# Performance work log

Measured on AMD Instinct MI355X. Metric: run time of the kernel, lower is better.

## Reference

```python
"""Hybrid bidirectional encoder trunk of DEPTH layers with parallel head groups (Hymba-style).

Each layer: x <- x + W_out( concat[ RMSNorm_A(A(h)) * silu(g_A), RMSNorm_B(B(h)) * silu(g_B) ] ),
with h = RMSNorm(x) and all q/k/v/gate columns from ONE combined input projection of h.
  A: grouped-query attention, per-head RMS-normalised q/k, 2-D axial rotary positions
     (row = t // GRID_W, col = t % GRID_W), dense bidirectional, swept in 128-query blocks.
  B: LongNet-style dilated sliding-window attention, centred (window, dilation) patterns
     (128,1), (512,4), (2048,16), keys gathered by stride, ALiBi distance penalty, the three
     pattern outputs merged per position weighted by their softmax denominators.
Final RMSNorm.
Inputs: x (BATCH, SEQ, D_MODEL) float32 plus stacked per-layer weights.
Output: (BATCH, SEQ, D_MODEL).
"""
import jax, jax.numpy as jnp
from jax import lax
import numpy as np

D_MODEL = 2048
BATCH = 2
SEQ = 8192
DEPTH = 4

HEAD_DIM = 128
A_HEADS = 8
A_KV_HEADS = 2
A_GROUP = A_HEADS // A_KV_HEADS
B_HEADS = 8
D_A = A_HEADS * HEAD_DIM
D_B = B_HEADS * HEAD_DIM
KV_DIM = A_KV_HEADS * HEAD_DIM
D_MIX = D_A + D_B
D_IN = 2 * D_A + 2 * KV_DIM + 4 * D_B
GRID_W = 64
AXIS_DIM = HEAD_DIM // 2
ROPE_THETA = 10000.0
Q_BLOCK = 128
DILATED_PATTERNS = ((128, 1), (512, 4), (2048, 16))
MAX_REACH = 1024
ALIBI_SLOPES = (2.0 ** -np.arange(1, B_HEADS + 1)).astype(np.float32)
SCALE = HEAD_DIM ** -0.5
EPS = 1e-6
NEG_INF = -1e30


def rms_norm(x, w):
    xf = x.astype(jnp.float32)
    y = xf * lax.rsqrt(jnp.mean(xf * xf, axis=-1, keepdims=True) + EPS)
    return (y * w.astype(jnp.float32)).astype(x.dtype)


def axial_rope_tables(T):
    rows = T // GRID_W
    row = jnp.broadcast_to(jnp.arange(rows, dtype=jnp.float32)[:, None], (rows, GRID_W)).reshape(-1)
    col = jnp.broadcast_to(jnp.arange(GRID_W, dtype=jnp.float32)[None, :], (rows, GRID_W)).reshape(-1)
    inv_freq = ROPE_THETA ** (-jnp.arange(0, AXIS_DIM, 2, dtype=jnp.float32) / AXIS_DIM)
    ang_r = row[:, None] * inv_freq[None, :]
    ang_c = col[:, None] * inv_freq[None, :]
    return (jnp.cos(ang_r), jnp.sin(ang_r), jnp.cos(ang_c), jnp.sin(ang_c))


def rotate_axis(x, cos, sin):
    x1, x2 = jnp.split(x, 2, axis=-1)
    return jnp.concatenate([x1 * cos - x2 * sin, x1 * sin + x2 * cos], axis=-1)


def apply_axial_rope(x, tables):
    cr, sr, cc, sc = tables
    xf = x.astype(jnp.float32)
    out = jnp.concatenate([rotate_axis(xf[..., :AXIS_DIM], cr, sr),
                           rotate_axis(xf[..., AXIS_DIM:], cc, sc)], axis=-1)
    return out.astype(x.dtype)


def axial_gqa(q, k, v, q_gain, k_gain, tables):
    B_, T = q.shape[0], q.shape[1]
    nb = T // Q_BLOCK
    q = apply_axial_rope(rms_norm(q, q_gain).transpose(0, 2, 1, 3), tables)
    k = apply_axial_rope(rms_norm(k, k_gain).transpose(0, 2, 1, 3), tables)
    v = v.transpose(0, 2, 1, 3)
    qb = jnp.moveaxis(q.reshape(B_, A_KV_HEADS, A_GROUP, nb, Q_BLOCK, HEAD_DIM), 3, 0)

    def one_block(qblk):
        s = jnp.einsum('bkgqd,bksd->bkgqs', qblk, k, preferred_element_type=jnp.float32) * SCALE
        p = jax.nn.softmax(s, axis=-1).astype(v.dtype)
        return jnp.einsum('bkgqs,bksd->bkgqd', p, v)

    o = lax.map(one_block, qb)
    o = jnp.moveaxis(o, 0, 3).reshape(B_, A_HEADS, T, HEAD_DIM)
    return o.transpose(0, 2, 1, 3).reshape(B_, T, D_A)


def dilated_attention(q, k, v):
    B_, T = q.shape[0], q.shape[1]
    nb = T // Q_BLOCK
    q = q.transpose(0, 2, 1, 3)
    pad = ((0, 0), (0, 0), (MAX_REACH, MAX_REACH), (0, 0))
    kp = jnp.pad(k.transpose(0, 2, 1, 3), pad)
    vp = jnp.pad(v.transpose(0, 2, 1, 3), pad)
    span = Q_BLOCK + 2 * MAX_REACH
    qb = jnp.moveaxis(q.reshape(B_, B_HEADS, nb, Q_BLOCK, HEAD_DIM), 2, 0)

    patterns = []
    for w, d in DILATED_PATTERNS:
        n = w // (2 * d)
        offs = (np.arange(-n, n + 1) * d).astype(np.int32)
        idx = np.arange(Q_BLOCK, dtype=np.int32)[:, None] + MAX_REACH + offs[None, :]
        bias = -ALIBI_SLOPES[:, None, None] * np.abs(offs).astype(np.float32)[None, None, :]
        patterns.append((offs, idx, bias))

    def one_block(args):
        blk, qblk = args
        t0 = blk * Q_BLOCK
        kc = lax.dynamic_slice_in_dim(kp, t0, span, axis=2)
        vc = lax.dynamic_slice_in_dim(vp, t0, span, axis=2)
        outs, lses = [], []
        for offs, idx, bias in patterns:
            kg = kc[:, :, idx, :]
            vg = vc[:, :, idx, :]
            pos = t0 + jnp.arange(Q_BLOCK)[:, None] + offs[None, :]
            valid = (pos >= 0) & (pos < T)
            s = jnp.einsum('bhqd,bhqjd->bhqj', qblk, kg, preferred_element_type=jnp.float32) * SCALE + bias
            s = jnp.where(valid, s, NEG_INF)
            lse = jax.nn.logsumexp(s, axis=-1, keepdims=True)
            p = jnp.exp(s - lse).astype(vg.dtype)
            outs.append(jnp.einsum('bhqj,bhqjd->bhqd', p, vg, preferred_element_type=jnp.float32))
            lses.append(lse)
        wts = jax.nn.softmax(jnp.stack(lses, axis=0), axis=0)
        o = jnp.sum(wts * jnp.stack(outs, axis=0), axis=0)
        return o.astype(qblk.dtype)

    o = lax.map(one_block, (jnp.arange(nb), qb))
    o = jnp.moveaxis(o, 0, 2).reshape(B_, B_HEADS, T, HEAD_DIM)
    return o.transpose(0, 2, 1, 3).reshape(B_, T, D_B)


def setup_inputs(seed: int = 0) -> dict:
    key = jax.random.key(seed)
    ks = jax.random.split(key, 9)
    f32 = jnp.float32
    x = jax.random.normal(ks[0], (BATCH, SEQ, D_MODEL), f32)
    norm_w = 1.0 + 0.02 * jax.random.normal(ks[1], (DEPTH, D_MODEL), f32)
    w_in = jax.random.normal(ks[2], (DEPTH, D_MODEL, D_IN), f32) * D_MODEL ** -0.5
    q_norm_a = 1.0 + 0.02 * jax.random.normal(ks[3], (DEPTH, HEAD_DIM), f32)
    k_norm_a = 1.0 + 0.02 * jax.random.normal(ks[4], (DEPTH, HEAD_DIM), f32)
    out_norm_a = 1.0 + 0.02 * jax.random.normal(ks[5], (DEPTH, D_A), f32)
    out_norm_b = 1.0 + 0.02 * jax.random.normal(ks[6], (DEPTH, D_B), f32)
    w_out = jax.random.normal(ks[7], (DEPTH, D_MIX, D_MODEL), f32) * D_MIX ** -0.5
    final_norm = 1.0 + 0.02 * jax.random.normal(ks[8], (D_MODEL,), f32)
    return {'x': x, 'norm_w': norm_w, 'w_in': w_in, 'q_norm_a': q_norm_a, 'k_norm_a': k_norm_a,
            'out_norm_a': out_norm_a, 'out_norm_b': out_norm_b, 'w_out': w_out, 'final_norm': final_norm}


def reference(x, norm_w, w_in, q_norm_a, k_norm_a, out_norm_a, out_norm_b, w_out, final_norm):
    B_, T, _ = x.shape
    tables = axial_rope_tables(T)
    splits = [int(s) for s in np.cumsum([D_A, KV_DIM, KV_DIM, D_A, D_B, D_B, D_B])]
    for l in range(DEPTH):
        h = rms_norm(x, norm_w[l])
        proj = h @ w_in[l]
        q_a, k_a, v_a, g_a, q_b, k_b, v_b, g_b = jnp.split(proj, splits, axis=-1)
        y_a = axial_gqa(q_a.reshape(B_, T, A_HEADS, HEAD_DIM),
                        k_a.reshape(B_, T, A_KV_HEADS, HEAD_DIM),
                        v_a.reshape(B_, T, A_KV_HEADS, HEAD_DIM),
                        q_norm_a[l], k_norm_a[l], tables)
        y_b = dilated_attention(q_b.reshape(B_, T, B_HEADS, HEAD_DIM),
                                k_b.reshape(B_, T, B_HEADS, HEAD_DIM),
                                v_b.reshape(B_, T, B_HEADS, HEAD_DIM))
        y = jnp.concatenate([rms_norm(y_a, out_norm_a[l]) * jax.nn.silu(g_a),
                             rms_norm(y_b, out_norm_b[l]) * jax.nn.silu(g_b)], axis=-1)
        x = x + y @ w_out[l]
    return rms_norm(x, final_norm)
```

## Files before the change

### kernel.hip

```cpp
#include <hip/hip_runtime.h>
#include <hip/hip_bf16.h>
#include <hip/hip_cooperative_groups.h>
#include <cstdio>
#include <cstdint>
namespace cg = cooperative_groups;

#ifndef MK_DUP
#define MK_DUP 0
#endif
#define DUPREP(k) for (int rep_ = 0; rep_ < 1 + ((MK_DUP >> (k)) & 1); ++rep_)
#ifndef MK_ONE_LAUNCH
#define MK_ONE_LAUNCH 1
#endif

constexpr int BATCH = 2, T = 8192, DM = 2048, DEPTH = 4, HD = 128, DA = 1024, DB = 1024, DIN = 6656, M = BATCH * T;
constexpr int C_QA = 0, C_KA = 1024, C_VA = 1280, C_GA = 1536, C_QB = 2560, C_KB = 3584, C_VB = 4608, C_GB = 5632;
constexpr int H_QA = 0, H_KA = 8, H_VA = 10, H_GA = 12, H_QB = 20, H_KB = 28, H_VB = 36, H_GB = 44;
constexpr float EPS = 1e-6f;
__device__ __forceinline__ int otid() { int t = threadIdx.x; asm volatile("" : "+v"(t)); return t; }

namespace pg8 {
#define PG8_LAS __attribute__((address_space(3)))
typedef unsigned short bf16_t;
typedef short bf16x8 __attribute__((ext_vector_type(8)));
typedef float f32x4 __attribute__((ext_vector_type(4)));
typedef unsigned u32x4 __attribute__((ext_vector_type(4)));
constexpr int BM = 256, BK = 64, HALF = 128, HTB = HALF * BK * 2  , STAGE_BYTES = 8 * HTB, NXCD = 8, WGM = 8;

__host__ __device__ __forceinline__ int lds_byte(int r, int c) { const int st = (r >> 4) * 2 + (c >> 5), rr = r & 15, cc = c & 31, ob = rr * 64 + cc * 2; return st * 1024 + (ob ^ (((ob >> 9) & 1) << 5)); }
__host__ __device__ __forceinline__ void stage_rc(int b, int& R, int& C) { const int st = b / 1024, sb = b % 1024, swz = sb ^ (((sb >> 9) & 1) << 5); R = (st >> 1) * 16 + swz / 64; C = (st & 1) * 32 + (swz % 64) / 2; }
__host__ __device__ __forceinline__ int perm32(int rho) { const int n = rho >> 4, i = rho & 15; return 8 * (i >> 2) + 4 * n + (i & 3); }

struct Unit { int pm, pn; };
struct Gemm { const bf16_t* A; const bf16_t* Bt; int M, N, K; };

struct StaticOrder {
    int nM, nN, nwg, G, c;
    __host__ __device__ void init(int M, int N, int G_, int c_) { nM = M / BM; nN = N / BM; nwg = nM * nN; G = G_; c = c_; }
    __host__ __device__ bool next(int i, Unit& u) const {
        const long L = (long)i * G + c; if (L >= nwg) return false;
        int wgid = (int)L; { const int q = nwg / NXCD, r = nwg % NXCD, xcd = wgid % NXCD, off = wgid / NXCD; wgid = (xcd < r ? xcd * (q + 1) : r * (q + 1) + (xcd - r) * q) + off; }
        const int nig = WGM * nN, gid = wgid / nig, fm = gid * WGM, gsz = (nM - fm) < WGM ? (nM - fm) : WGM;
        u.pm = fm + ((wgid % nig) % gsz); u.pn = (wgid % nig) / gsz; return true;
    }
    __device__ __forceinline__ void a_ready(const Unit&) const {}
    __device__ __forceinline__ void done(const Unit&) const {}
};

__device__ __forceinline__ unsigned cvt_pk_bf16(float lo, float hi) { unsigned r; asm volatile("v_cvt_pk_bf16_f32 %0, %1, %2" : "=v"(r) : "v"(lo), "v"(hi)); return r; }
typedef float f32x2 __attribute__((ext_vector_type(2)));
__device__ __forceinline__ f32x2 gelu_pk(f32x2 v) {
    const f32x2 av = __builtin_elementwise_abs(v), d = av * 0.2316418882f + 1.0f;
    f32x2 t; t.x = __builtin_amdgcn_rcpf(d.x); t.y = __builtin_amdgcn_rcpf(d.y);
    f32x2 q = t * 0.5307027145f + (-0.7265760135f); q = q * t + 0.7107068705f; q = q * t + (-0.142248368f); q = q * t + 0.127414796f; q = q * t;
    const f32x2 s = (v * v) * (-0.72134752044f);
    f32x2 e; e.x = __builtin_amdgcn_exp2f(s.x); e.y = __builtin_amdgcn_exp2f(s.y);
    const f32x2 m = v * (q * e), r = v - m;
    f32x2 o; o.x = v.x < 0.f ? m.x : r.x; o.y = v.y < 0.f ? m.y : r.y; return o;
}

template <int ACT  > struct EpiBf16 {
    static constexpr bool PERM = true, AFTER_DRAIN = false; static_assert(ACT == 0 || ACT == 1, "EpiBf16: ACT is 0 (none) or 1 (gelu_pk)");
    bf16_t* O; int ldc; const float* bias; int split_cols; size_t split_stride; float scale0;
    __device__ __forceinline__ void operator()(const f32x4 (&acc)[2][2][4][2], const Unit& u, int wr, int wc, int fr, int fq) const {
        const int row0 = u.pm * BM + wr * 64 + fr; int colt = u.pn * BM; bf16_t* base = O;
        float sc = 1.f; if (split_cols) { const int t = colt / split_cols; base += (size_t)t * split_stride; colt -= t * split_cols; if (t == 0) sc = scale0; }
        const int col0 = colt + wc * 32 + 8 * fq, bcol0 = u.pn * BM + wc * 32 + 8 * fq;
        f32x4 bv[2][2];
#pragma unroll
        for (int bj = 0; bj < 2; ++bj)
#pragma unroll
            for (int n = 0; n < 2; ++n) bv[bj][n] = bias ? *(const f32x4*)(bias + bcol0 + bj * HALF + 4 * n) : (f32x4){0.f, 0.f, 0.f, 0.f};
#pragma unroll
        for (int ai = 0; ai < 2; ++ai)
#pragma unroll
            for (int m = 0; m < 4; ++m) { bf16_t* rowp = base + (size_t)(row0 + ai * HALF + m * 16) * ldc + col0;
#pragma unroll
                for (int bj = 0; bj < 2; ++bj) { f32x4 v0 = acc[ai][bj][m][0] + bv[bj][0], v1 = acc[ai][bj][m][1] + bv[bj][1];
                    if (ACT == 1) { f32x2 a = gelu_pk((f32x2){v0[0], v0[1]}), b = gelu_pk((f32x2){v0[2], v0[3]}), c = gelu_pk((f32x2){v1[0], v1[1]}), d = gelu_pk((f32x2){v1[2], v1[3]});
                        v0 = (f32x4){a.x, a.y, b.x, b.y}; v1 = (f32x4){c.x, c.y, d.x, d.y}; }
                    v0 = v0 * sc; v1 = v1 * sc; u32x4 w; w.x = cvt_pk_bf16(v0[0], v0[1]); w.y = cvt_pk_bf16(v0[2], v0[3]); w.z = cvt_pk_bf16(v1[0], v1[1]); w.w = cvt_pk_bf16(v1[2], v1[3]);
                    *(u32x4*)(rowp + bj * HALF) = w; } }
    }
};
struct EpiHeadMajor {
    static constexpr bool PERM = true, AFTER_DRAIN = false;
    bf16_t* O; int Mrows; const float* rowsq; float inv_k, eps;
    __device__ __forceinline__ void operator()(const f32x4 (&acc)[2][2][4][2], const Unit& u, int wr, int wc, int fr, int fq) const {
        const int row0 = u.pm * BM + wr * 64 + fr, col0 = wc * 32 + 8 * fq;
#pragma unroll
        for (int ai = 0; ai < 2; ++ai) {
            f32x4 pa[4], pb[4];
#pragma unroll
            for (int m = 0; m < 4; ++m) { const f32x4* pp = (const f32x4*)(rowsq + (size_t)(row0 + ai * HALF + m * 16) * 32 + 8 * fq); pa[m] = pp[0]; pb[m] = pp[1]; }
#pragma unroll
            for (int m = 0; m < 4; ++m) { const int row = row0 + ai * HALF + m * 16; const f32x4 a = pa[m], b = pb[m];
                float sq = ((a[0] + a[1]) + (a[2] + a[3])) + ((b[0] + b[1]) + (b[2] + b[3])); sq += __shfl_xor(sq, 16); sq += __shfl_xor(sq, 32);
                const float rs = 1.0f / sqrtf(sq * inv_k + eps);
#pragma unroll
                for (int bj = 0; bj < 2; ++bj) { const f32x4 v0 = acc[ai][bj][m][0] * rs, v1 = acc[ai][bj][m][1] * rs;
                    u32x4 w; w.x = cvt_pk_bf16(v0[0], v0[1]); w.y = cvt_pk_bf16(v0[2], v0[3]); w.z = cvt_pk_bf16(v1[0], v1[1]); w.w = cvt_pk_bf16(v1[2], v1[3]);
                    *(u32x4*)(O + ((size_t)(u.pn * 2 + bj) * Mrows + row) * HALF + col0) = w; } }
            asm volatile("" ::: "memory"); }
    }
};
struct EpiResF32 {
    static constexpr bool PERM = false, AFTER_DRAIN = false;
    const float* base; float* out; bf16_t* xb; float* rowsq; int ldc;
    __device__ __forceinline__ void operator()(const f32x4 (&acc)[2][2][4][2], const Unit& u, int wr, int wc, int fr, int fq) const {
        typedef unsigned u32x2v __attribute__((ext_vector_type(2)));
        const int col0 = u.pn * BM + wc * 32 + 4 * fq;
#pragma unroll
        for (int ai = 0; ai < 2; ++ai)
#pragma unroll
            for (int m = 0; m < 4; ++m) { const int row = u.pm * BM + ai * HALF + wr * 64 + m * 16 + fr; const size_t off = (size_t)row * ldc + col0; float ss = 0.f;
#pragma unroll
                for (int bj = 0; bj < 2; ++bj)
#pragma unroll
                    for (int n = 0; n < 2; ++n) { const f32x4 v = *(const f32x4*)(base + off + bj * HALF + n * 16) + acc[ai][bj][m][n];
                        *(f32x4*)(out + off + bj * HALF + n * 16) = v;
                        ss += (v[0] * v[0] + v[1] * v[1]) + (v[2] * v[2] + v[3] * v[3]);
                        u32x2v w; w.x = cvt_pk_bf16(v[0], v[1]); w.y = cvt_pk_bf16(v[2], v[3]);
                        *(u32x2v*)(xb + off + bj * HALF + n * 16) = w; }
                ss += __shfl_xor(ss, 16); ss += __shfl_xor(ss, 32);
                if (fq == 0) rowsq[(size_t)row * 32 + u.pn * 4 + wc] = ss; }
    }
};


template <class Epi, class Sched, bool ALIGN_EPI = false, bool SP2 = false>
__device__ __forceinline__ void gemm_phase(PG8_LAS unsigned char* lds, const Gemm g, const Sched& S, const Epi& E) {
    const int tid = otid(), wid = __builtin_amdgcn_readfirstlane(tid >> 6), lane = tid & 63, wr = wid >> 2, wc = wid & 3, fr = lane & 15, fq = lane >> 4;
    const int K = g.K, nt = K / BK;
    unsigned voffA[2], voffB[2];
#pragma unroll
    for (int i = 0; i < 2; ++i) { int R, C; stage_rc(tid * 16 + i * 8192, R, C); const int Rb = Epi::PERM ? ((R & ~31) + perm32(R & 31)) : R;
        voffA[i] = (unsigned)(R * K + C) * 2u; voffB[i] = (unsigned)(Rb * K + C) * 2u; }
    const size_t kstep = (size_t)(BK * 2);
    const size_t hstep = (size_t)HALF * K * 2;
    const size_t tstep = 2 * hstep;
    const unsigned ldsw = (unsigned)wid * 1024u;
    const int aoff = lds_byte(wr * 64 + fr, fq * 8), boff = lds_byte(wc * 32 + fr, fq * 8);
#define PG8_SA(b, h) (((b) * 2 + (h)) * HTB)
#define PG8_SB(b, h) ((4 + (b) * 2 + (h)) * HTB)
#define PG8_STAGE(bufoff, gbase, voff) do { _Pragma("unroll") for (int _i = 0; _i < 2; ++_i) \
        __builtin_amdgcn_global_load_lds((const unsigned*)((const char*)(gbase) + (voff)[_i]), (PG8_LAS unsigned*)(lds + (bufoff) + ldsw + _i * 8192), 16, 0, 0); } while (0)
#define PG8_LDA(dst, b, h) do { _Pragma("unroll") for (int m = 0; m < 4; ++m) _Pragma("unroll") for (int k = 0; k < 2; ++k) dst[m][k] = *(const PG8_LAS bf16x8*)(lds + PG8_SA(b, h) + aoff + m * 2048 + k * 1024); } while (0)
#define PG8_LDB(dst, b, h) do { _Pragma("unroll") for (int n = 0; n < 2; ++n) _Pragma("unroll") for (int k = 0; k < 2; ++k) dst[n][k] = *(const PG8_LAS bf16x8*)(lds + PG8_SB(b, h) + boff + n * 2048 + k * 1024); } while (0)
#define PG8_MMA(ai, bj, At, Bt) do { __builtin_amdgcn_s_setprio(1); _Pragma("unroll") for (int m = 0; m < 4; ++m) _Pragma("unroll") for (int n = 0; n < 2; ++n) _Pragma("unroll") for (int k = 0; k < 2; ++k) \
        acc[ai][bj][m][n] = __builtin_amdgcn_mfma_f32_16x16x32_bf16(Bt[n][k], At[m][k], acc[ai][bj][m][n], 0, 0, 0); __builtin_amdgcn_s_setprio(0); } while (0)
#define PG8_WAIT_V(n) asm volatile("s_waitcnt vmcnt(" #n ")" ::: "memory")
#define PG8_WAIT_L(n) asm volatile("s_waitcnt lgkmcnt(" #n ")" ::: "memory")
#define PG8_BAR __builtin_amdgcn_s_barrier()
#define PG8_SCHED __builtin_amdgcn_sched_barrier(0)
    Unit cur, nxt; int ui = 0;
    if (!S.next(0, cur)) return;
    f32x4 acc[2][2][4][2];
#pragma unroll
    for (int a = 0; a < 2; ++a)
#pragma unroll
        for (int b = 0; b < 2; ++b)
#pragma unroll
            for (int m = 0; m < 4; ++m)
#pragma unroll
                for (int n = 0; n < 2; ++n) acc[a][b][m][n] = (f32x4){0.f, 0.f, 0.f, 0.f};
    bf16x8 At[4][2], B0[2][2], B1[2][2];
    const char* cA = (const char*)g.A + (size_t)cur.pm * tstep; const char* cB = (const char*)g.Bt + (size_t)cur.pn * tstep;
    S.a_ready(cur);
    if constexpr (SP2) {
        PG8_STAGE(PG8_SB(0, 0), cB, voffB); PG8_STAGE(PG8_SB(0, 1), cB + hstep, voffB); PG8_STAGE(PG8_SA(0, 0), cA, voffA); PG8_STAGE(PG8_SA(0, 1), cA + hstep, voffA);
        if (wr == 1) PG8_BAR;
        PG8_WAIT_V(2); PG8_BAR;
        PG8_STAGE(PG8_SB(1, 0), cB + kstep, voffB); PG8_STAGE(PG8_SA(1, 0), cA + kstep, voffA); PG8_STAGE(PG8_SB(1, 1), cB + hstep + kstep, voffB);
        PG8_WAIT_V(6); PG8_BAR;
    } else {
        PG8_STAGE(PG8_SB(0, 0), cB, voffB); PG8_STAGE(PG8_SA(0, 0), cA, voffA); PG8_STAGE(PG8_SB(0, 1), cB + hstep, voffB); PG8_STAGE(PG8_SA(0, 1), cA + hstep, voffA);
        if (wr == 1) PG8_BAR;
        PG8_WAIT_V(4); PG8_BAR;
        PG8_STAGE(PG8_SB(1, 0), cB + kstep, voffB); PG8_STAGE(PG8_SA(1, 0), cA + kstep, voffA); PG8_STAGE(PG8_SB(1, 1), cB + hstep + kstep, voffB);
        PG8_WAIT_V(6); PG8_BAR;
    }
    for (;;) {
        const bool has_next = S.next(ui + 1, nxt);
        const char* nA = has_next ? (const char*)g.A + (size_t)nxt.pm * tstep : cA; const char* nB = has_next ? (const char*)g.Bt + (size_t)nxt.pn * tstep : cB;
        for (int t = 0; t < nt; t += 2) {
            const bool last = (t == nt - 2);
            const char* a1 = cA + (size_t)(t + 1) * kstep;
            const char* a2 = last ? nA : cA + (size_t)(t + 2) * kstep; const char* b2 = last ? nB : cB + (size_t)(t + 2) * kstep;
            const char* a3 = a2 + kstep; const char* b3 = b2 + kstep;
            if (last && has_next) S.a_ready(nxt);
            if constexpr (SP2) {
            PG8_LDB(B0, 0, 0); PG8_LDB(B1, 0, 1); PG8_SCHED; PG8_LDA(At, 0, 0); PG8_STAGE(PG8_SA(1, 1), a1 + hstep, voffA);
            PG8_WAIT_V(8); PG8_WAIT_L(0); PG8_BAR; PG8_MMA(0, 0, At, B0); PG8_MMA(0, 1, At, B1); PG8_BAR; PG8_SCHED;
            PG8_LDA(At, 0, 1); PG8_STAGE(PG8_SB(0, 0), b2, voffB); PG8_STAGE(PG8_SB(0, 1), b2 + hstep, voffB); PG8_STAGE(PG8_SA(0, 0), a2, voffA);
            PG8_WAIT_V(8); PG8_WAIT_L(0); PG8_BAR; PG8_MMA(1, 0, At, B0); PG8_MMA(1, 1, At, B1); PG8_BAR; PG8_SCHED;
            PG8_LDB(B0, 1, 0); PG8_LDB(B1, 1, 1); PG8_SCHED; PG8_LDA(At, 1, 0); PG8_STAGE(PG8_SA(0, 1), a2 + hstep, voffA);
            PG8_WAIT_V(8); PG8_WAIT_L(0); PG8_BAR; PG8_MMA(0, 0, At, B0); PG8_MMA(0, 1, At, B1); PG8_BAR; PG8_SCHED;
            PG8_LDA(At, 1, 1); PG8_STAGE(PG8_SB(1, 0), b3, voffB); PG8_STAGE(PG8_SB(1, 1), b3 + hstep, voffB); PG8_STAGE(PG8_SA(1, 0), a3, voffA);
            PG8_WAIT_V(8); PG8_WAIT_L(0); PG8_BAR; PG8_MMA(1, 0, At, B0); PG8_MMA(1, 1, At, B1); PG8_BAR; PG8_SCHED;
            } else {
            PG8_LDB(B0, 0, 0); PG8_SCHED; PG8_LDA(At, 0, 0); PG8_STAGE(PG8_SA(1, 1), a1 + hstep, voffA);
            PG8_WAIT_L(8); PG8_BAR; PG8_WAIT_L(0); PG8_MMA(0, 0, At, B0); PG8_BAR; PG8_SCHED;
            PG8_LDB(B1, 0, 1); PG8_STAGE(PG8_SB(0, 0), b2, voffB);
            PG8_BAR; PG8_WAIT_L(0); PG8_MMA(0, 1, At, B1); PG8_BAR;
            PG8_LDA(At, 0, 1); PG8_STAGE(PG8_SA(0, 0), a2, voffA);
            PG8_BAR; PG8_WAIT_L(0); PG8_MMA(1, 0, At, B0); PG8_BAR; PG8_SCHED;
            PG8_STAGE(PG8_SB(0, 1), b2 + hstep, voffB);
            PG8_WAIT_V(6); PG8_BAR; PG8_MMA(1, 1, At, B1); PG8_BAR;
            PG8_LDB(B0, 1, 0); PG8_SCHED; PG8_LDA(At, 1, 0); PG8_STAGE(PG8_SA(0, 1), a2 + hstep, voffA);
            PG8_WAIT_L(8); PG8_BAR; PG8_WAIT_L(0); PG8_MMA(0, 0, At, B0); PG8_BAR; PG8_SCHED;
            PG8_LDB(B1, 1, 1); PG8_STAGE(PG8_SB(1, 0), b3, voffB);
            PG8_BAR; PG8_WAIT_L(0); PG8_MMA(0, 1, At, B1); PG8_BAR;
            PG8_LDA(At, 1, 1); PG8_STAGE(PG8_SA(1, 0), a3, voffA);
            PG8_BAR; PG8_WAIT_L(0); PG8_MMA(1, 0, At, B0); PG8_BAR; PG8_SCHED;
            PG8_STAGE(PG8_SB(1, 1), b3 + hstep, voffB);
            PG8_WAIT_V(6); PG8_BAR; PG8_MMA(1, 1, At, B1); PG8_BAR;
            }
        }
        if constexpr (ALIGN_EPI) { if (wr == 0) PG8_BAR; }
        if constexpr (!Epi::AFTER_DRAIN) { E(acc, cur, wr, wc, fr, fq); S.done(cur); }
        if (!has_next) break;
#pragma unroll
        for (int a = 0; a < 2; ++a)
#pragma unroll
            for (int b = 0; b < 2; ++b)
#pragma unroll
                for (int m = 0; m < 4; ++m)
#pragma unroll
                    for (int n = 0; n < 2; ++n) acc[a][b][m][n] = (f32x4){0.f, 0.f, 0.f, 0.f};
        cur = nxt; cA = nA; cB = nB; ++ui;
        if constexpr (ALIGN_EPI) { if (wr == 1) PG8_BAR; }
    }
    PG8_WAIT_V(0);
    if constexpr (!ALIGN_EPI) { if (wr == 0) PG8_BAR; }
    PG8_BAR;
    if constexpr (Epi::AFTER_DRAIN) { E.fused(acc, cur, wr, wc, fr, fq, lds, wid, lane); S.done(cur); }
#undef PG8_SA
#undef PG8_SB
#undef PG8_STAGE
#undef PG8_LDA
#undef PG8_LDB
#undef PG8_MMA
#undef PG8_WAIT_V
#undef PG8_WAIT_L
#undef PG8_BAR
#undef PG8_SCHED
}
}
#define PG8_SP2 true
#define PG8_ALIGN true
namespace att {
using bf16 = __hip_bfloat16;
constexpr int D = 128, NW = 8, QBLK = 32, KVBLK = 64;
constexpr float SCALE = 0.088388347648318440f;
constexpr float THR = 8.f;
constexpr size_t SHM_V = KVBLK * D * 2, SHM_K = KVBLK * D * 2, SHM_ATTN = 2 * SHM_V + 2 * SHM_K + NW * 64 * 4;
using bf16x8 = __attribute__((ext_vector_type(8))) short;
using s16x4  = __attribute__((ext_vector_type(4))) short;
using f32x16 = __attribute__((ext_vector_type(16))) float;
using f32x8  = __attribute__((ext_vector_type(8))) float;
using u32x4  = __attribute__((ext_vector_type(4))) unsigned;
#define KSWZ(row, colB) ((row) * 256 + ((colB) ^ (((row) & 7) << 4)))
#define SBAR() __builtin_amdgcn_sched_barrier(0)
__device__ __forceinline__ int crow(int r, int hi) { return (r & 3) + 8 * (r >> 2) + 4 * hi; }
__device__ __forceinline__ unsigned cvtpk(float lo, float hi) {
  unsigned r; asm volatile("v_cvt_pk_bf16_f32 %0, %1, %2" : "=v"(r) : "v"(lo), "v"(hi)); return r;
}
template <typename TIn> struct Stage;
template <> struct Stage<bf16>  { using T = bf16x8;
  __device__ static __forceinline__ T ld8(const bf16* p) { return *reinterpret_cast<const bf16x8*>(p); }
  __device__ static __forceinline__ bf16x8 tobf(T x) { return x; } };
template <> struct Stage<float> { using T = f32x8;
  __device__ static __forceinline__ T ld8(const float* p) { return *reinterpret_cast<const f32x8*>(p); }
  __device__ static __forceinline__ bf16x8 tobf(T x) {
    u32x4 w = {cvtpk(x[0], x[1]), cvtpk(x[2], x[3]), cvtpk(x[4], x[5]), cvtpk(x[6], x[7])}; return *reinterpret_cast<bf16x8*>(&w); } };

__device__ __forceinline__ void partialSM(f32x16& p0, f32x16& p1, float& m_reg, float& mn, float& alpha) {
  constexpr float C = SCALE * 1.4426950408889634f;
// ... 160 lines not shown
constexpr size_t WS_W1T = 0;
constexpr size_t WS_W2T = 104 * MiB;
constexpr size_t WS_H = 136 * MiB;
constexpr size_t WS_PROJ = 200 * MiB;
constexpr size_t WS_YA = 408 * MiB;
constexpr size_t WS_YB = 440 * MiB;
constexpr size_t WS_LSE = 536 * MiB;
constexpr size_t WS_ROPE = 538 * MiB;
constexpr size_t WS_XB = 540 * MiB;
constexpr size_t WS_ROWSQ = 604 * MiB;
constexpr size_t WS_END = 616 * MiB;
static_assert((size_t)DEPTH * DIN * DM * 2 <= WS_W2T - WS_W1T && (size_t)M * DIN * 2 <= WS_YA - WS_PROJ && (size_t)3 * M * DB * 2 <= WS_LSE - WS_YB, "ws map");
constexpr int LDS_BYTES = 147456;
constexpr int N_PHASES = 2 + 5 * DEPTH;

__device__ __forceinline__ unsigned f2bf(float f) { unsigned u = __builtin_bit_cast(unsigned, f); return (u + 0x7fffu + ((u >> 16) & 1u)) >> 16; }
__device__ __forceinline__ unsigned pk2(float lo, float hi) { return f2bf(lo) | (f2bf(hi) << 16); }
__device__ __forceinline__ float bflo(unsigned w) { return __uint_as_float(w << 16); }
__device__ __forceinline__ float bfhi(unsigned w) { return __uint_as_float(w & 0xffff0000u); }
__device__ __forceinline__ float wave_sum(float v) {
#pragma unroll
    for (int o = 1; o < 64; o <<= 1) v += __shfl_xor(v, o);
    return v;
}

__device__ const float INV_FREQ[32] = {1.000000000e+00f, 7.498942614e-01f, 5.623413324e-01f, 4.216965139e-01f, 3.162277639e-01f, 2.371373773e-01f, 1.778279394e-01f, 1.333521307e-01f,
    1.000000015e-01f, 7.498941571e-02f, 5.623413250e-02f, 4.216965288e-02f, 3.162277490e-02f, 2.371373773e-02f, 1.778279431e-02f, 1.333521493e-02f,
    9.999999776e-03f, 7.498941850e-03f, 5.623413250e-03f, 4.216964822e-03f, 3.162277630e-03f, 2.371373586e-03f, 1.778279431e-03f, 1.333521446e-03f,
    1.000000047e-03f, 7.498942432e-04f, 5.623413017e-04f, 4.216965172e-04f, 3.162277571e-04f, 2.371373703e-04f, 1.778279402e-04f, 1.333521504e-04f};

__device__ __forceinline__ void sincos_acc(float a, float& s, float& c) {
    const double x = (double)a, kd = __builtin_rint(x * 0.63661977236758134308);
    const int k = (int)kd; const double r = x - kd * 1.57079632679489661923, r2 = r * r;
    const double sp = r * (1.0 + r2 * (-1.0 / 6 + r2 * (1.0 / 120 + r2 * (-1.0 / 5040 + r2 * (1.0 / 362880 + r2 * (-1.0 / 39916800 + r2 * (1.0 / 6227020800.0)))))));
    const double cp = 1.0 + r2 * (-0.5 + r2 * (1.0 / 24 + r2 * (-1.0 / 720 + r2 * (1.0 / 40320 + r2 * (-1.0 / 3628800 + r2 * (1.0 / 479001600.0 + r2 * (-1.0 / 87178291200.0)))))));
    const int q = k & 3;
    const double sv = (q == 0) ? sp : (q == 1) ? cp : (q == 2) ? -sp : -cp, cv = (q == 0) ? cp : (q == 1) ? -sp : (q == 2) ? -cp : sp;
    s = (float)sv; c = (float)cv;
}

__device__ __forceinline__ void p0_transpose_item(const float* W, int K, int N, bf16_t* WT, LAS float* scr, int item, int lane, const float* kscale) {
    const int nblk = N / 32, kb = item / nblk, nb = item % nblk, k0 = 64 * kb, n0 = 32 * nb;
#pragma unroll 8
    for (int i = 0; i < 32; ++i) { const int kk = 2 * i + (lane >> 5); scr[kk * 33 + (lane & 31)] = W[(size_t)(k0 + kk) * N + n0 + (lane & 31)] * (kscale ? kscale[k0 + kk] : 1.0f); }
    LDS_WAIT(); asm volatile("" ::: "memory");
    const int c = lane & 7;
#pragma unroll
    for (int j = 0; j < 4; ++j) { const int n = (lane >> 3) + 8 * j; const LAS float* s = scr + (8 * c) * 33 + n;
        v4u o; o.x = pk2(s[0 * 33], s[1 * 33]); o.y = pk2(s[2 * 33], s[3 * 33]); o.z = pk2(s[4 * 33], s[5 * 33]); o.w = pk2(s[6 * 33], s[7 * 33]);
        *(v4u*)(WT + (size_t)(n0 + n) * K + k0 + 8 * c) = o; }
    LDS_WAIT(); asm volatile("" ::: "memory");
}

#define XB_TMO      128
#define XB_XCNT(j)  (256  + 64 * (j))
#define XB_XSUB(j)  (1280 + 64 * (j))
#define XB_XGEN(j)  (2304 + 64 * (j))
#define XB_TOP      3328
#define XB_TOPGEN   3392
#define XCD_BAR_WORDS 3456
#define XB_SPIN_CAP (1u << 18)

__device__ __forceinline__ unsigned xb_ld(unsigned* p)              { return __hip_atomic_load(p, __ATOMIC_RELAXED, __HIP_MEMORY_SCOPE_AGENT); }
__device__ __forceinline__ unsigned xb_add(unsigned* p, unsigned v) { return __hip_atomic_fetch_add(p, v, __ATOMIC_RELAXED, __HIP_MEMORY_SCOPE_AGENT); }
__device__ __forceinline__ unsigned xb_xcc_id() { return (unsigned)__builtin_amdgcn_s_getreg((3 << 11) | 20) & 0xFu; }
#define XB_SPIN(cond, bar) do { unsigned _sp = 0; while (cond) { __builtin_amdgcn_s_sleep(1); \
    if ((++_sp & 255u) == 0u) { if (xb_ld(&(bar)[XB_TMO])) break; if (_sp > XB_SPIN_CAP) { atomicAdd(&(bar)[XB_TMO], 1u); break; } } } } while (0)

struct XcdBarrier {
    unsigned* bar; unsigned x;
    volatile LAS unsigned* st;
};

__device__ __forceinline__ XcdBarrier xcd_barrier_post(unsigned* bar, volatile LAS unsigned* st) {
    XcdBarrier b; b.bar = bar; b.x = xb_xcc_id(); b.st = st;
    if (threadIdx.x == 0) (void)xb_add(&bar[XB_XCNT(b.x)], 1u);
    return b;
}
__device__ __forceinline__ void xcd_barrier_complete(unsigned* bar, unsigned x, unsigned& nloc, unsigned& nx) {
    const unsigned G = gridDim.x * gridDim.y * gridDim.z;
    unsigned sum, cnt, mine, sp = 0u;
    for (;;) {
        sum = 0u; cnt = 0u; mine = 0u;
#pragma unroll
        for (unsigned j = 0; j < 16; ++j) { const unsigned c = xb_ld(&bar[XB_XCNT(j)]); sum += c; cnt += (c > 0u) ? 1u : 0u; mine = (j == x) ? c : mine; }
        if (sum == G) break;
        __builtin_amdgcn_s_sleep(1);
        if ((++sp & 255u) == 0u) { if (xb_ld(&bar[XB_TMO])) break; if (sp > XB_SPIN_CAP) { atomicAdd(&bar[XB_TMO], 1u); break; } }
    }
    nloc = mine > 0u ? mine : 1u; nx = cnt > 0u ? cnt : 1u;
}

__device__ __forceinline__ void xcd_barrier(const XcdBarrier& b) {
    asm volatile("s_waitcnt vmcnt(0)" ::: "memory");
    __syncthreads();
    if (threadIdx.x == 0) {
        unsigned* bar = b.bar;
        __builtin_amdgcn_s_waitcnt(0);
        unsigned nloc = b.st[0], nx = b.st[1];
        if (nloc == 0u) { xcd_barrier_complete(bar, b.x, nloc, nx); b.st[0] = nloc; b.st[1] = nx; }
        const unsigned old = xb_add(&bar[XB_XSUB(b.x)], 1u);
        const unsigned gen = old / nloc;
        if (old + 1u == (gen + 1u) * nloc) {
            __builtin_amdgcn_fence(__ATOMIC_RELEASE, "agent");
            asm volatile("s_waitcnt vmcnt(0)" ::: "memory");
            const unsigned og = xb_add(&bar[XB_TOP], 1u);
            const unsigned tg = og / nx;
            if (og + 1u == (tg + 1u) * nx) xb_add(&bar[XB_TOPGEN], 1u);
            else XB_SPIN(xb_ld(&bar[XB_TOPGEN]) == tg, bar);
            __builtin_amdgcn_fence(__ATOMIC_ACQUIRE, "agent");
            xb_add(&bar[XB_XGEN(b.x)], 1u);
            asm volatile("s_waitcnt vmcnt(0)" ::: "memory");
        } else {
            XB_SPIN(xb_ld(&bar[XB_XGEN(b.x)]) == gen, bar);
            __builtin_amdgcn_fence(__ATOMIC_ACQUIRE, "agent");
            asm volatile("s_waitcnt vmcnt(0)" ::: "memory");
        }
    }
    __syncthreads();
}

constexpr size_t WS_CTL = 539 * MiB, CTL_BYTES = 16384;
constexpr int MISC_OFF = 131072 + 320;
struct Params { const float *x, *norm_w, *w_in, *qn, *kn, *ona, *onb, *w_out, *fnorm; float* out; unsigned char* ws; int ph_lo, ph_hi; };

__global__ void __launch_bounds__(512, 2) mk_fwd(Params p) {
    extern __shared__ __attribute__((aligned(16))) unsigned char lds[];
    volatile LAS unsigned* MISC = (volatile LAS unsigned*)((LAS unsigned char*)lds + MISC_OFF);
    if (threadIdx.x < 32) MISC[threadIdx.x] = 0u;
    __syncthreads();
    XcdBarrier bar = xcd_barrier_post((unsigned*)(p.ws + WS_CTL), MISC + 8);
    for (int ph = p.ph_lo; ph < p.ph_hi; ++ph) {
        const int tid = otid(), lane = tid & 63, wave = __builtin_amdgcn_readfirstlane(tid >> 6);
        int G = gridDim.x, bx = blockIdx.x; asm volatile("" : "+s"(G), "+s"(bx));
        const int vcu = (G % 8 == 0) ? (bx % 8) * (G / 8) + bx / 8 : bx;
        const int gw = vcu * 8 + wave, NGW = G * 8;
        size_t zoff = 0; asm volatile("" : "+s"(zoff));
        unsigned char* ws = p.ws + zoff;
        bf16_t* W1T = (bf16_t*)(ws + WS_W1T); bf16_t* W2T = (bf16_t*)(ws + WS_W2T); bf16_t* H = (bf16_t*)(ws + WS_H); bf16_t* PROJ = (bf16_t*)(ws + WS_PROJ);
        bf16_t* YA = (bf16_t*)(ws + WS_YA); bf16_t* YB = (bf16_t*)(ws + WS_YB); float* LSE = (float*)(ws + WS_LSE);
        float* RCOS = (float*)(ws + WS_ROPE); float* RSIN = RCOS + 192 * 32;
        bf16_t* XB = (bf16_t*)(ws + WS_XB); float* ROWSQ = (float*)(ws + WS_ROWSQ);
        if (ph == 0) {
            LAS float* scr = (LAS float*)((LAS unsigned char*)lds + wave * 16384);
            constexpr int I1 = (DM / 64) * (DIN / 32), I2 = (DM / 64) * (DM / 32), IL = I1 + I2;
            DUPREP(0) for (int it = gw; it < DEPTH * IL; it += NGW) {
                const int l = it / IL, r = it % IL;
                if (r < I1) p0_transpose_item(p.w_in + (size_t)l * DM * DIN, DM, DIN, W1T + (size_t)l * DIN * DM, scr, r, lane, p.norm_w + (size_t)l * DM);
                else p0_transpose_item(p.w_out + (size_t)l * DM * DM, DM, DM, W2T + (size_t)l * DM * DM, scr, r - I1, lane, nullptr);
            }
            for (int m = gw; m < M; m += NGW) {
                const f32x4* xr = (const f32x4*)(p.x + (size_t)m * DM) + lane; v2u* o8 = (v2u*)(XB + (size_t)m * DM) + lane; float sq = 0.f;
#pragma unroll
                for (int j = 0; j < 8; ++j) { const f32x4 v = xr[64 * j]; sq += (v.x * v.x + v.y * v.y) + (v.z * v.z + v.w * v.w); v2u w; w.x = pk2(v.x, v.y); w.y = pk2(v.z, v.w); o8[64 * j] = w; }
                sq = wave_sum(sq); if (lane < 32) ROWSQ[(size_t)m * 32 + lane] = (lane == 0) ? sq : 0.f;
            }
            for (int i = gw * 64 + lane; i < 192 * 32; i += NGW * 64) {
                const int pos = i >> 5, f = i & 31; const float pv = (float)(pos < 128 ? pos : pos - 128);
                float s, c; sincos_acc(pv * INV_FREQ[f], s, c); RCOS[i] = c; RSIN[i] = s;
            }
        } else if (ph == N_PHASES - 1) {
            for (int m = gw; m < M; m += NGW) {
                f32x4* xr = (f32x4*)(p.out + (size_t)m * DM) + lane; const f32x4* wr_ = (const f32x4*)p.fnorm + lane;
                const float rstd = 1.0f / sqrtf(wave_sum(lane < 32 ? ROWSQ[((size_t)DEPTH * M + m) * 32 + lane] : 0.f) * (1.0f / DM) + EPS);
#pragma unroll
                for (int j = 0; j < 8; ++j) xr[64 * j] = xr[64 * j] * rstd * wr_[64 * j];
            }
        } else {
            const int l = (ph - 1) / 5, st = (ph - 1) % 5 + 1;
            const float* xin = (l == 0) ? p.x : p.out;
            if (st == 1) {
                pg8::Gemm g{XB, W1T + (size_t)l * DIN * DM, M, DIN, DM}; pg8::StaticOrder S; S.init(M, DIN, G, bx);
                pg8::EpiHeadMajor E{PROJ, M, ROWSQ + (size_t)l * M * 32, 1.0f / DM, EPS};
#ifndef MK_NO_G1
                DUPREP(2) pg8::gemm_phase<pg8::EpiHeadMajor, pg8::StaticOrder, PG8_ALIGN, PG8_SP2>((PG8_LAS unsigned char*)lds, g, S, E);
#endif
            } else if (st == 2) {
                const float* qg = p.qn + l * HD; const float* kg = p.kn + l * HD;
                for (int it = gw; it < M * 10 / 4; it += NGW) {
                    const int g = it * 4 + (lane >> 4), row = g / 10, hs = g - row * 10;
                    const int j = lane & 15, half = j >> 3, jj = j & 7, e = half * 64 + 4 * jj;
                    bf16_t* pp = PROJ + ((size_t)hs * M + row) * HD + e;
                    const v2u a = *(const v2u*)pp, b = *(const v2u*)(pp + 32);
                    float x1[4] = {bflo(a.x), bfhi(a.x), bflo(a.y), bfhi(a.y)}, x2[4] = {bflo(b.x), bfhi(b.x), bflo(b.y), bfhi(b.y)};
                    float ss = 0.f;
#pragma unroll
                    for (int i = 0; i < 4; ++i) ss += x1[i] * x1[i] + x2[i] * x2[i];
                    ss += __shfl_xor(ss, 1); ss += __shfl_xor(ss, 2); ss += __shfl_xor(ss, 4); ss += __shfl_xor(ss, 8);
                    const float rstd = 1.0f / sqrtf(ss * (1.0f / HD) + EPS);
                    const float* gn = (hs < 8) ? qg : kg;
                    const f32x4 g1 = *(const f32x4*)(gn + e), g2 = *(const f32x4*)(gn + e + 32);
                    const int t = row & (T - 1), pos = half ? 128 + (t & 63) : (t >> 6);
                    const f32x4 cs = *(const f32x4*)(RCOS + pos * 32 + 4 * jj), sn = *(const f32x4*)(RSIN + pos * 32 + 4 * jj);
                    float o1[4], o2[4];
#pragma unroll
                    for (int i = 0; i < 4; ++i) { const float y1 = x1[i] * rstd * g1[i], y2 = x2[i] * rstd * g2[i]; o1[i] = y1 * cs[i] - y2 * sn[i]; o2[i] = y1 * sn[i] + y2 * cs[i]; }
                    v2u w1, w2; w1.x = pk2(o1[0], o1[1]); w1.y = pk2(o1[2], o1[3]); w2.x = pk2(o2[0], o2[1]); w2.y = pk2(o2[2], o2[3]);
                    *(v2u*)pp = w1; *(v2u*)(pp + 32) = w2;
                }
#ifndef MK_NO_DIL
                DUPREP(3) for (int u = vcu; u < 1536; u += G) {
                    const int pt = u >> 9, rem = u & 511, b = rem >> 8, h = (rem >> 5) & 7, w = rem & 31;
                    const int d = (pt == 0) ? 1 : (pt == 1) ? 4 : 16, res = w & (d - 1), blk = w / d, i0 = blk * 256, nsub = T / d;
                    const float slope = __builtin_amdgcn_exp2f(-(float)(h + 1));
                    const float nslopeC = -slope * (float)d * att::LOG2E;
                    const size_t tok0 = (size_t)b * T + res;
                    const att::bf16* Pb = (const att::bf16*)PROJ + ((size_t)h * M + tok0) * HD;
                    const long rs = (long)d * HD;
                    att::attn_body<true>(Pb + (size_t)H_QB * M * HD + (long)i0 * rs, Pb + (size_t)H_KB * M * HD, Pb + (size_t)H_VB * M * HD, rs, rs,
                                         (att::bf16*)YB + ((size_t)pt * M + tok0 + (size_t)i0 * d) * DB + h * HD, (long)d * DB,
                                         LSE + ((size_t)pt * M + tok0 + (size_t)i0 * d) * 8 + h, d * 8, i0, nsub, nslopeC, 0, (char*)lds);
                }
#endif
            } else if (st == 3) {
#ifndef MK_NO_DENSE
                DUPREP(4) for (int u = vcu; u < 512; u += G) {
                    const int combo = u >> 7, b = combo >> 1, kvh = combo & 1, h = kvh * 4 + ((u >> 5) & 3), qb = u & 31;
                    const att::bf16* Pb = (const att::bf16*)PROJ + (size_t)b * T * HD;
                    att::attn_body<false>(Pb + ((size_t)(H_QA + h) * M + qb * 256) * HD, Pb + (size_t)(H_KA + kvh) * M * HD, Pb + (size_t)(H_VA + kvh) * M * HD, HD, HD,
                                          (att::bf16*)YA + ((size_t)b * T + qb * 256) * DA + h * HD, DA, nullptr, 0, 0, 0, 0.f, T, (char*)lds);
                }
#endif
            } else if (st == 4) {
                const float* wa = p.ona + (size_t)l * DA; const float* wb = p.onb + (size_t)l * DB;
                DUPREP(5) for (int m = gw; m < M; m += NGW) {
                    float ya[2][8], yb[2][8]; float ssa = 0.f, ssb = 0.f;
#pragma unroll
                    for (int j = 0; j < 2; ++j) { const int c = lane + 64 * j, hh = c >> 4;
                        const v4u a = *(const v4u*)(YA + (size_t)m * DA + 8 * c);
                        ya[j][0] = bflo(a.x); ya[j][1] = bfhi(a.x); ya[j][2] = bflo(a.y); ya[j][3] = bfhi(a.y); ya[j][4] = bflo(a.z); ya[j][5] = bfhi(a.z); ya[j][6] = bflo(a.w); ya[j][7] = bfhi(a.w);
                        const float l0 = LSE[((size_t)0 * M + m) * 8 + hh], l1 = LSE[((size_t)1 * M + m) * 8 + hh], l2 = LSE[((size_t)2 * M + m) * 8 + hh];
                        const float mx = fmaxf(l0, fmaxf(l1, l2)); const float e0 = __builtin_amdgcn_exp2f(l0 - mx), e1 = __builtin_amdgcn_exp2f(l1 - mx), e2 = __builtin_amdgcn_exp2f(l2 - mx);
                        const float inv = 1.0f / (e0 + e1 + e2); const float w0 = e0 * inv, w1 = e1 * inv, w2 = e2 * inv;
                        const v4u b0 = *(const v4u*)(YB + ((size_t)0 * M + m) * DB + 8 * c), b1 = *(const v4u*)(YB + ((size_t)1 * M + m) * DB + 8 * c), b2 = *(const v4u*)(YB + ((size_t)2 * M + m) * DB + 8 * c);
                        yb[j][0] = w0 * bflo(b0.x) + w1 * bflo(b1.x) + w2 * bflo(b2.x); yb[j][1] = w0 * bfhi(b0.x) + w1 * bfhi(b1.x) + w2 * bfhi(b2.x);
                        yb[j][2] = w0 * bflo(b0.y) + w1 * bflo(b1.y) + w2 * bflo(b2.y); yb[j][3] = w0 * bfhi(b0.y) + w1 * bfhi(b1.y) + w2 * bfhi(b2.y);
                        yb[j][4] = w0 * bflo(b0.z) + w1 * bflo(b1.z) + w2 * bflo(b2.z); yb[j][5] = w0 * bfhi(b0.z) + w1 * bfhi(b1.z) + w2 * bfhi(b2.z);
                        yb[j][6] = w0 * bflo(b0.w) + w1 * bflo(b1.w) + w2 * bflo(b2.w); yb[j][7] = w0 * bfhi(b0.w) + w1 * bfhi(b1.w) + w2 * bfhi(b2.w);
#pragma unroll
                        for (int i = 0; i < 8; ++i) { ssa += ya[j][i] * ya[j][i]; ssb += yb[j][i] * yb[j][i]; } }
                    const float ra = 1.0f / sqrtf(wave_sum(ssa) * (1.0f / DA) + EPS), rb = 1.0f / sqrtf(wave_sum(ssb) * (1.0f / DB) + EPS);
#pragma unroll
                    for (int j = 0; j < 2; ++j) { const int c = lane + 64 * j;
                        const v4u ga = *(const v4u*)(PROJ + ((size_t)(H_GA + (c >> 4)) * M + m) * HD + 8 * (c & 15)), gb = *(const v4u*)(PROJ + ((size_t)(H_GB + (c >> 4)) * M + m) * HD + 8 * (c & 15));
                        const float gaf[8] = {bflo(ga.x), bfhi(ga.x), bflo(ga.y), bfhi(ga.y), bflo(ga.z), bfhi(ga.z), bflo(ga.w), bfhi(ga.w)};
                        const float gbf[8] = {bflo(gb.x), bfhi(gb.x), bflo(gb.y), bfhi(gb.y), bflo(gb.z), bfhi(gb.z), bflo(gb.w), bfhi(gb.w)};
                        const f32x4 wa0 = *(const f32x4*)(wa + 8 * c), wa1 = *(const f32x4*)(wa + 8 * c + 4), wb0 = *(const f32x4*)(wb + 8 * c), wb1 = *(const f32x4*)(wb + 8 * c + 4);
                        float za[8], zb[8];
#pragma unroll
                        for (int i = 0; i < 8; ++i) { const float wai = i < 4 ? wa0[i & 3] : wa1[i & 3], wbi = i < 4 ? wb0[i & 3] : wb1[i & 3];
                            const float sa = gaf[i] / (1.0f + __expf(-gaf[i])), sb = gbf[i] / (1.0f + __expf(-gbf[i]));
                            za[i] = ya[j][i] * ra * wai * sa; zb[i] = yb[j][i] * rb * wbi * sb; }
                        v4u oa, ob; oa.x = pk2(za[0], za[1]); oa.y = pk2(za[2], za[3]); oa.z = pk2(za[4], za[5]); oa.w = pk2(za[6], za[7]);
                        ob.x = pk2(zb[0], zb[1]); ob.y = pk2(zb[2], zb[3]); ob.z = pk2(zb[4], zb[5]); ob.w = pk2(zb[6], zb[7]);
                        *(v4u*)(H + (size_t)m * DM + 8 * c) = oa; *(v4u*)(H + (size_t)m * DM + DA + 8 * c) = ob; }
                }
            } else {
                pg8::Gemm g{H, W2T + (size_t)l * DM * DM, M, DM, DM}; pg8::StaticOrder S; S.init(M, DM, G, bx);
                pg8::EpiResF32 E{xin, p.out, XB, ROWSQ + (size_t)(l + 1) * M * 32, DM};
#ifndef MK_NO_G2
                pg8::gemm_phase<pg8::EpiResF32, pg8::StaticOrder, PG8_ALIGN, PG8_SP2>((PG8_LAS unsigned char*)lds, g, S, E);
#endif
            }
        }
        if (ph + 1 < p.ph_hi) { if (ph == 0) cg::this_grid().sync(); else xcd_barrier(bar); if (MK_DUP & 64) xcd_barrier(bar); }
    }
}

extern "C" void kernel_launch(void* const* d_in, const int* in_sizes, int n_in, void* d_out, int out_size, void* d_ws, size_t ws_size, hipStream_t stream) {
    static int grid = 0;
    if (grid == 0) {
        if (n_in != 9 || in_sizes[0] != M * DM || out_size != M * DM || ws_size < WS_END) { fprintf(stderr, "kernel_launch: unexpected shapes (n_in %d, ws %zu)\n", n_in, ws_size); grid = -1; return; }
        int dev = 0, cus = 0, per_cu = 0;
        hipGetDevice(&dev); hipDeviceGetAttribute(&cus, hipDeviceAttributeMultiprocessorCount, dev);
        if (hipFuncSetAttribute((const void*)mk_fwd, hipFuncAttributeMaxDynamicSharedMemorySize, LDS_BYTES) != hipSuccess) { fprintf(stderr, "kernel_launch: hipFuncSetAttribute failed\n"); grid = -1; return; }
        if (hipOccupancyMaxActiveBlocksPerMultiprocessor(&per_cu, (const void*)mk_fwd, 512, LDS_BYTES) != hipSuccess || per_cu < 1) per_cu = 1;
        (void)hipGetLastError();
        grid = cus * per_cu;
    }
    if (grid < 0) return;
    Params p{};
    p.x = (const float*)d_in[0]; p.norm_w = (const float*)d_in[1]; p.w_in = (const float*)d_in[2]; p.qn = (const float*)d_in[3]; p.kn = (const float*)d_in[4];
    p.ona = (const float*)d_in[5]; p.onb = (const float*)d_in[6]; p.w_out = (const float*)d_in[7]; p.fnorm = (const float*)d_in[8];
    p.out = (float*)d_out; p.ws = (unsigned char*)d_ws;
    if (hipMemsetAsync((char*)d_ws + WS_CTL, 0, CTL_BYTES, stream) != hipSuccess) { fprintf(stderr, "kernel_launch: memset failed\n"); return; }
#if MK_ONE_LAUNCH
    p.ph_lo = 0; p.ph_hi = N_PHASES;
    void* args[] = {&p};
    hipError_t e = hipLaunchCooperativeKernel((const void*)mk_fwd, dim3(grid), dim3(512), args, LDS_BYTES, stream);
    if (e != hipSuccess) fprintf(stderr, "kernel_launch: cooperative launch failed: %s (grid %d)\n", hipGetErrorString(e), grid);
#else
    for (int ph = 0; ph < N_PHASES; ++ph) { p.ph_lo = ph; p.ph_hi = ph + 1; hipLaunchKernelGGL(mk_fwd, dim3(grid), dim3(512), LDS_BYTES, stream, p); }
#endif
}
```

Before: 6.353 ms.

## Keep residual stream in bf16 only, dropping fp32 residual reads and writes

The residual stream is now carried only as bf16 (XB) instead of fp32 plus a bf16 copy. The W_out epilogue reads the bf16 residual, adds the accumulator, and writes bf16 back. It also uses the PERM layout so each lane handles 8 contiguous columns with 16-byte accesses. The row sums of squares are computed from the rounded values, and the final norm reads XB. This removes large fp32 loads and stores per layer but accumulates bf16 rounding error across layers in the residual.

Result: faster. 6.029 ms (-5.1%).

```diff
diff --git a/kernel.hip b/kernel.hip
--- a/kernel.hip
+++ b/kernel.hip
@@ -105,25 +105,30 @@
     }
 };
 struct EpiResF32 {
-    static constexpr bool PERM = false, AFTER_DRAIN = false;
-    const float* base; float* out; bf16_t* xb; float* rowsq; int ldc;
+    static constexpr bool PERM = true, AFTER_DRAIN = false;
+    bf16_t* xb; float* rowsq; int ldc;
     __device__ __forceinline__ void operator()(const f32x4 (&acc)[2][2][4][2], const Unit& u, int wr, int wc, int fr, int fq) const {
-        typedef unsigned u32x2v __attribute__((ext_vector_type(2)));
-        const int col0 = u.pn * BM + wc * 32 + 4 * fq;
-#pragma unroll
-        for (int ai = 0; ai < 2; ++ai)
+        const int col0 = u.pn * BM + wc * 32 + 8 * fq;
+#pragma unroll
+        for (int ai = 0; ai < 2; ++ai) {
+            u32x4 pre[4][2];
+#pragma unroll
+            for (int m = 0; m < 4; ++m) { const size_t off = (size_t)(u.pm * BM + ai * HALF + wr * 64 + m * 16 + fr) * ldc + col0;
+#pragma unroll
+                for (int bj = 0; bj < 2; ++bj) pre[m][bj] = *(const u32x4*)(xb + off + bj * HALF); }
+            asm volatile("" ::: "memory");
 #pragma unroll
             for (int m = 0; m < 4; ++m) { const int row = u.pm * BM + ai * HALF + wr * 64 + m * 16 + fr; const size_t off = (size_t)row * ldc + col0; float ss = 0.f;
 #pragma unroll
-                for (int bj = 0; bj < 2; ++bj)
-#pragma unroll
-                    for (int n = 0; n < 2; ++n) { const f32x4 v = *(const f32x4*)(base + off + bj * HALF + n * 16) + acc[ai][bj][m][n];
-                        *(f32x4*)(out + off + bj * HALF + n * 16) = v;
-                        ss += (v[0] * v[0] + v[1] * v[1]) + (v[2] * v[2] + v[3] * v[3]);
-                        u32x2v w; w.x = cvt_pk_bf16(v[0], v[1]); w.y = cvt_pk_bf16(v[2], v[3]);
-                        *(u32x2v*)(xb + off + bj * HALF + n * 16) = w; }
+                for (int bj = 0; bj < 2; ++bj) { const u32x4 pb = pre[m][bj]; const f32x4 a0 = acc[ai][bj][m][0], a1 = acc[ai][bj][m][1];
+                    u32x4 w; w.x = cvt_pk_bf16(__uint_as_float(pb.x << 16) + a0[0], __uint_as_float(pb.x & 0xffff0000u) + a0[1]); w.y = cvt_pk_bf16(__uint_as_float(pb.y << 16) + a0[2], __uint_as_float(pb.y & 0xffff0000u) + a0[3]);
+                    w.z = cvt_pk_bf16(__uint_as_float(pb.z << 16) + a1[0], __uint_as_float(pb.z & 0xffff0000u) + a1[1]); w.w = cvt_pk_bf16(__uint_as_float(pb.w << 16) + a1[2], __uint_as_float(pb.w & 0xffff0000u) + a1[3]);
+#pragma unroll
+                    for (int q = 0; q < 4; ++q) { const float r0 = __uint_as_float(w[q] << 16), r1 = __uint_as_float(w[q] & 0xffff0000u); ss += r0 * r0 + r1 * r1; }
+                    *(u32x4*)(xb + off + bj * HALF) = w; }
                 ss += __shfl_xor(ss, 16); ss += __shfl_xor(ss, 32);
                 if (fq == 0) rowsq[(size_t)row * 32 + u.pn * 4 + wc] = ss; }
+            asm volatile("" ::: "memory"); }
     }
 };
 
@@ -590,7 +595,8 @@
             for (int m = gw; m < M; m += NGW) {
                 const f32x4* xr = (const f32x4*)(p.x + (size_t)m * DM) + lane; v2u* o8 = (v2u*)(XB + (size_t)m * DM) + lane; float sq = 0.f;
 #pragma unroll
-                for (int j = 0; j < 8; ++j) { const f32x4 v = xr[64 * j]; sq += (v.x * v.x + v.y * v.y) + (v.z * v.z + v.w * v.w); v2u w; w.x = pk2(v.x, v.y); w.y = pk2(v.z, v.w); o8[64 * j] = w; }
+                for (int j = 0; j < 8; ++j) { const f32x4 v = xr[64 * j]; v2u w; w.x = pk2(v.x, v.y); w.y = pk2(v.z, v.w); o8[64 * j] = w;
+                    const float r0 = bflo(w.x), r1 = bfhi(w.x), r2 = bflo(w.y), r3 = bfhi(w.y); sq += (r0 * r0 + r1 * r1) + (r2 * r2 + r3 * r3); }
                 sq = wave_sum(sq); if (lane < 32) ROWSQ[(size_t)m * 32 + lane] = (lane == 0) ? sq : 0.f;
             }
             for (int i = gw * 64 + lane; i < 192 * 32; i += NGW * 64) {
@@ -599,14 +605,13 @@
             }
         } else if (ph == N_PHASES - 1) {
             for (int m = gw; m < M; m += NGW) {
-                f32x4* xr = (f32x4*)(p.out + (size_t)m * DM) + lane; const f32x4* wr_ = (const f32x4*)p.fnorm + lane;
+                f32x4* xr = (f32x4*)(p.out + (size_t)m * DM) + lane; const f32x4* wr_ = (const f32x4*)p.fnorm + lane; const v2u* xb8 = (const v2u*)(XB + (size_t)m * DM) + lane;
                 const float rstd = 1.0f / sqrtf(wave_sum(lane < 32 ? ROWSQ[((size_t)DEPTH * M + m) * 32 + lane] : 0.f) * (1.0f / DM) + EPS);
 #pragma unroll
-                for (int j = 0; j < 8; ++j) xr[64 * j] = xr[64 * j] * rstd * wr_[64 * j];
+                for (int j = 0; j < 8; ++j) { const v2u w = xb8[64 * j]; const f32x4 v = {bflo(w.x), bfhi(w.x), bflo(w.y), bfhi(w.y)}; xr[64 * j] = v * rstd * wr_[64 * j]; }
             }
         } else {
             const int l = (ph - 1) / 5, st = (ph - 1) % 5 + 1;
-            const float* xin = (l == 0) ? p.x : p.out;
             if (st == 1) {
                 pg8::Gemm g{XB, W1T + (size_t)l * DIN * DM, M, DIN, DM}; pg8::StaticOrder S; S.init(M, DIN, G, bx);
                 pg8::EpiHeadMajor E{PROJ, M, ROWSQ + (size_t)l * M * 32, 1.0f / DM, EPS};
@@ -695,7 +700,7 @@
                 }
             } else {
                 pg8::Gemm g{H, W2T + (size_t)l * DM * DM, M, DM, DM}; pg8::StaticOrder S; S.init(M, DM, G, bx);
-                pg8::EpiResF32 E{xin, p.out, XB, ROWSQ + (size_t)(l + 1) * M * 32, DM};
+                pg8::EpiResF32 E{XB, ROWSQ + (size_t)(l + 1) * M * 32, DM};
 #ifndef MK_NO_G2
                 pg8::gemm_phase<pg8::EpiResF32, pg8::StaticOrder, PG8_ALIGN, PG8_SP2>((PG8_LAS unsigned char*)lds, g, S, E);
 #endif
```
